# Kernel tuning notes

Hardware: AMD Instinct MI355X
Metric: run time of the kernel (lower is better)

The kernel has to match this reference:

```python
"""Two layers of a hybrid autoregressive decoder trunk with parallel gated token mixers.

Each layer l does the following:
  h  = x + 1/2 * SwiGLU_1(RMSNorm(x))                      (macaron half-step FFN, before mixing)
  u  = RMSNorm(h)
  P  = u @ W_in[l]   (one combined projection, columns partitioned into
        [diff q | diff k | diff v | swa q | swa k | swa v | mem q | 3 branch gates])
  A  = causal differential attention (8 heads, ALiBi, lambda-weighted difference of two softmax maps)
  Bw = causal sliding-window GQA (window 128, 8 q / 2 kv heads, ALiBi, learned per-head sinks), banded blocks
  C  = cross-attention from u into 256 memory tokens (4 heads)
  m  = sig(g_A)*(A W_A) + sig(g_B)*(Bw W_B) + sig(g_C)*(C W_C)   (per-channel gates from u)
  h  = h + m @ W_out[l]
  x  = h + 1/2 * SwiGLU_2(RMSNorm(h))                      (macaron half-step FFN, after mixing)
Output: RMSNorm(x) with a final gain.

Inputs: x (BATCH, SEQ, D_MODEL), mem (BATCH, MEM_LEN, D_MODEL), per-layer weights stacked on a
leading DEPTH axis. Output: (BATCH, SEQ, D_MODEL).
"""
import math
import jax, jax.numpy as jnp
from jax import lax
import numpy as np

D_MODEL = 1024
BATCH = 8
SEQ = 4096
DEPTH = 2

MEM_LEN = 256
BLOCK = 128
DIFF_HEADS = 8
DIFF_DK = 64
DIFF_DV = 2 * DIFF_DK
SWA_HEADS = 8
SWA_KV_HEADS = 2
SWA_HD = 64
WINDOW = 128
MEM_HEADS = 4
MEM_HD = 128
N_BRANCH = 3
D_FF = 2816
NEG_INF = -1e30
EPS = 1e-6

DIFF_QK_W = DIFF_HEADS * 2 * DIFF_DK
DIFF_V_W = DIFF_HEADS * DIFF_DV
SWA_Q_W = SWA_HEADS * SWA_HD
SWA_KV_W = SWA_KV_HEADS * SWA_HD
MEM_Q_W = MEM_HEADS * MEM_HD
GATE_W = N_BRANCH * D_MODEL
IN_SIZES = [DIFF_QK_W, DIFF_QK_W, DIFF_V_W, SWA_Q_W, SWA_KV_W, SWA_KV_W, MEM_Q_W, GATE_W]
IN_SPLITS = [int(v) for v in np.cumsum(IN_SIZES)[:-1]]
IN_W = int(sum(IN_SIZES))


def rms_norm(x, g):
    xf = x.astype(jnp.float32)
    y = xf * lax.rsqrt(jnp.mean(xf * xf, axis=-1, keepdims=True) + EPS)
    return (y * g.astype(jnp.float32)).astype(x.dtype)


def swiglu(x, wi, wo):
    a, b = jnp.split(x @ wi, 2, axis=-1)
    return (jax.nn.silu(a) * b) @ wo


def alibi_slopes(n):
    return jnp.asarray([2.0 ** (-8.0 * (i + 1) / n) for i in range(n)], dtype=jnp.float32)


def diff_attention(q, k, v, lam, slopes):
    """q,k: (B,S,H,2,DK); v: (B,S,H,DV); lam: scalar; causal, ALiBi on both maps."""
    B, S, H = q.shape[0], q.shape[1], q.shape[2]
    nb = S // BLOCK
    qb = q.reshape(B, nb, BLOCK, H, 2, DIFF_DK).transpose(1, 0, 3, 4, 2, 5)
    kt = k.transpose(0, 2, 3, 1, 4)
    vt = v.transpose(0, 2, 1, 3)
    pos_k = jnp.arange(S)
    scale = DIFF_DK ** -0.5

    def one_block(args):
        qblk, n = args
        s = jnp.einsum('bhmqd,bhmkd->bhmqk', qblk, kt).astype(jnp.float32) * scale
        dist = n * BLOCK + jnp.arange(BLOCK)[:, None] - pos_k[None, :]
        logits = s - slopes[None, :, None, None, None] * dist.astype(jnp.float32)
        logits = jnp.where(dist >= 0, logits, NEG_INF)
        p = jax.nn.softmax(logits, axis=-1)
        pd = p[:, :, 0] - lam * p[:, :, 1]
        return jnp.einsum('bhqk,bhkd->bhqd', pd.astype(v.dtype), vt)

    out = lax.map(one_block, (qb, jnp.arange(nb)))
    return out.transpose(1, 0, 3, 2, 4).reshape(B, S, H, DIFF_DV)


def swa_attention(q, k, v, sinks, slopes):
    """q: (B,S,H,HD); k,v: (B,S,KVH,HD); sinks: (H,). Banded blocks: each query block
    sees its own block and the previous one, masked to 0 <= t-s < WINDOW."""
    B, S = q.shape[0], q.shape[1]
    nb = S // BLOCK
    G = SWA_HEADS // SWA_KV_HEADS
    qb = q.reshape(B, nb, BLOCK, SWA_KV_HEADS, G, SWA_HD)
    kb = k.reshape(B, nb, BLOCK, SWA_KV_HEADS, SWA_HD)
    vb = v.reshape(B, nb, BLOCK, SWA_KV_HEADS, SWA_HD)

    def with_prev(t):
        prev = jnp.concatenate([jnp.zeros_like(t[:, :1]), t[:, :-1]], axis=1)
        return jnp.concatenate([prev, t], axis=2)

    kk, vv = with_prev(kb), with_prev(vb)
    s = jnp.einsum('bnqkgd,bnskd->bnkgqs', qb, kk).astype(jnp.float32) * (SWA_HD ** -0.5)
    qi = jnp.arange(BLOCK)
    sj = jnp.arange(2 * BLOCK)
    dist = qi[:, None] + BLOCK - sj[None, :]
    key_pos = jnp.arange(nb)[:, None] * BLOCK - BLOCK + sj[None, :]
    mask = ((dist >= 0) & (dist < WINDOW))[None] & (key_pos >= 0)[:, None, :]
    sl = slopes.reshape(SWA_KV_HEADS, G, 1, 1)
    logits = s - sl * dist.astype(jnp.float32)
    logits = jnp.where(mask[None, :, None, None], logits, NEG_INF)
    sink = jnp.broadcast_to(sinks.astype(jnp.float32).reshape(SWA_KV_HEADS, G, 1, 1),
                            logits.shape[:-1] + (1,))
    p = jax.nn.softmax(jnp.concatenate([logits, sink], axis=-1), axis=-1)[..., :-1]
    out = jnp.einsum('bnkgqs,bnskd->bnqkgd', p.astype(v.dtype), vv)
    return out.reshape(B, S, SWA_Q_W)


def memory_attention(q, mk, mv):
    """q: (B,S,MH,MHD); mk,mv: (B,M,MH,MHD). Memory is position-free and fully visible."""
    B, S = q.shape[0], q.shape[1]
    s = jnp.einsum('bshd,bmhd->bhsm', q, mk).astype(jnp.float32) * (MEM_HD ** -0.5)
    p = jax.nn.softmax(s, axis=-1)
    out = jnp.einsum('bhsm,bmhd->bshd', p.astype(mv.dtype), mv)
    return out.reshape(B, S, MEM_Q_W)


def setup_inputs(seed: int = 0) -> dict:
    key = jax.random.key(seed)
    ks = jax.random.split(key, 24)
    L, D, F = DEPTH, D_MODEL, D_FF

    def w(k, shape, fan_in):
        return jax.random.normal(k, shape, jnp.float32) * (fan_in ** -0.5)

    def gain(k, shape):
        return 1.0 + 0.01 * jax.random.normal(k, shape, jnp.float32)

    return {
        "x": jax.random.normal(ks[0], (BATCH, SEQ, D), jnp.float32),
        "mem": jax.random.normal(ks[1], (BATCH, MEM_LEN, D), jnp.float32),
        "ffn1_norm": gain(ks[2], (L, D)),
        "ffn1_wi": w(ks[3], (L, D, 2 * F), D),
        "ffn1_wo": w(ks[4], (L, F, D), F),
        "mix_norm": gain(ks[5], (L, D)),
        "w_in": w(ks[6], (L, D, IN_W), D),
        "diff_lambda": 0.1 * jax.random.normal(ks[7], (L, 4, DIFF_DK), jnp.float32),
        "diff_subnorm": gain(ks[8], (L, DIFF_DV)),
        "swa_sinks": 0.5 * jax.random.normal(ks[9], (L, SWA_HEADS), jnp.float32),
        "mem_norm": gain(ks[10], (L, D)),
        "w_mem_kv": w(ks[11], (L, D, 2 * MEM_Q_W), D),
        "w_br_diff": w(ks[12], (L, DIFF_V_W, D), DIFF_V_W),
        "w_br_swa": w(ks[13], (L, SWA_Q_W, D), SWA_Q_W),
        "w_br_mem": w(ks[14], (L, MEM_Q_W, D), MEM_Q_W),
        "w_out": w(ks[15], (L, D, D), D),
        "ffn2_norm": gain(ks[16], (L, D)),
        "ffn2_wi": w(ks[17], (L, D, 2 * F), D),
        "ffn2_wo": w(ks[18], (L, F, D), F),
        "final_norm": gain(ks[19], (D,)),
    }


def reference(x, mem, ffn1_norm, ffn1_wi, ffn1_wo, mix_norm, w_in, diff_lambda, diff_subnorm,
              swa_sinks, mem_norm, w_mem_kv, w_br_diff, w_br_swa, w_br_mem, w_out,
              ffn2_norm, ffn2_wi, ffn2_wo, final_norm):
    B, S = x.shape[0], x.shape[1]
    diff_slopes = alibi_slopes(DIFF_HEADS)
    swa_slopes = alibi_slopes(SWA_HEADS)
    for l in range(DEPTH):
        h = x + 0.5 * swiglu(rms_norm(x, ffn1_norm[l]), ffn1_wi[l], ffn1_wo[l])
        u = rms_norm(h, mix_norm[l])
        q_d, k_d, v_d, q_s, k_s, v_s, q_m, gates = jnp.split(u @ w_in[l], IN_SPLITS, axis=-1)
        lambda_init = 0.8 - 0.6 * math.exp(-0.3 * l)
        lp = diff_lambda[l].astype(jnp.float32)
        lam = jnp.exp(jnp.sum(lp[0] * lp[1])) - jnp.exp(jnp.sum(lp[2] * lp[3])) + lambda_init
        o_d = diff_attention(q_d.reshape(B, S, DIFF_HEADS, 2, DIFF_DK),
                             k_d.reshape(B, S, DIFF_HEADS, 2, DIFF_DK),
                             v_d.reshape(B, S, DIFF_HEADS, DIFF_DV), lam, diff_slopes)
        o_d = (rms_norm(o_d, diff_subnorm[l]) * (1.0 - lambda_init)).reshape(B, S, DIFF_V_W)
        o_s = swa_attention(q_s.reshape(B, S, SWA_HEADS, SWA_HD),
                            k_s.reshape(B, S, SWA_KV_HEADS, SWA_HD),
                            v_s.reshape(B, S, SWA_KV_HEADS, SWA_HD),
                            swa_sinks[l], swa_slopes)
        mk, mv = jnp.split(rms_norm(mem, mem_norm[l]) @ w_mem_kv[l], 2, axis=-1)
        M = mem.shape[1]
        o_m = memory_attention(q_m.reshape(B, S, MEM_HEADS, MEM_HD),
                               mk.reshape(B, M, MEM_HEADS, MEM_HD),
                               mv.reshape(B, M, MEM_HEADS, MEM_HD))
        g = jax.nn.sigmoid(gates).reshape(B, S, N_BRANCH, D_MODEL)
        merged = (g[:, :, 0] * (o_d @ w_br_diff[l])
                  + g[:, :, 1] * (o_s @ w_br_swa[l])
                  + g[:, :, 2] * (o_m @ w_br_mem[l]))
        h = h + merged @ w_out[l]
        x = h + 0.5 * swiglu(rms_norm(h, ffn2_norm[l]), ffn2_wi[l], ffn2_wo[l])
    return rms_norm(x, final_norm)
```

## Files before the change

### kernel.hip

```cpp
#include <hip/hip_runtime.h>
#include <hip/hip_cooperative_groups.h>
#include <cstdio>
#include <cstdint>
namespace cg = cooperative_groups;

#ifndef MK_N_LAUNCHES
#define MK_N_LAUNCHES 1
#endif

#ifndef AB_MASK
#define AB_MASK 255
#endif
#ifndef PROBE_SUB
#define PROBE_SUB 6
#endif
#ifndef PROBE_K
#define PROBE_K 0
#endif
#define LAS __attribute__((address_space(3)))
typedef unsigned short bf16_t;
typedef short bf16x8 __attribute__((ext_vector_type(8)));
typedef short s16x4 __attribute__((ext_vector_type(4)));
typedef float f32x4 __attribute__((ext_vector_type(4)));
typedef float f32x16 __attribute__((ext_vector_type(16)));
// ... 77 lines not shown
#define PG8_LDA(dst, b, h) do { _Pragma("unroll") for (int m = 0; m < 4; ++m) _Pragma("unroll") for (int k = 0; k < 2; ++k) dst[m][k] = *(const LAS bf16x8*)(lds + PG8_SA(b, h) + aoff + m * 2048 + k * 1024); } while (0)
#define PG8_LDB(dst, b, h) do { _Pragma("unroll") for (int n = 0; n < 2; ++n) _Pragma("unroll") for (int k = 0; k < 2; ++k) dst[n][k] = *(const LAS bf16x8*)(lds + PG8_SB(b, h) + boff + n * 2048 + k * 1024); } while (0)
#define PG8_MMA(ai, bj, At, Bt) do { __builtin_amdgcn_s_setprio(1); _Pragma("unroll") for (int m = 0; m < 4; ++m) _Pragma("unroll") for (int n = 0; n < 2; ++n) _Pragma("unroll") for (int k = 0; k < 2; ++k) \
        acc[ai][bj][m][n] = __builtin_amdgcn_mfma_f32_16x16x32_bf16(Bt[n][k], At[m][k], acc[ai][bj][m][n], 0, 0, 0); __builtin_amdgcn_s_setprio(0); } while (0)
#define PG8_WAIT_V(n) asm volatile("s_waitcnt vmcnt(" #n ")" ::: "memory")
#define PG8_WAIT_L(n) asm volatile("s_waitcnt lgkmcnt(" #n ")" ::: "memory")
#define PG8_BAR __builtin_amdgcn_s_barrier()
#define PG8_SCHED __builtin_amdgcn_sched_barrier(0)
    GUnit cur, nxt; int ui = 0;
    if (!S.next(0, cur)) return;
    f32x4 acc[2][2][4][2];
#pragma unroll
    for (int a = 0; a < 2; ++a)
#pragma unroll
        for (int b = 0; b < 2; ++b)
#pragma unroll
            for (int m = 0; m < 4; ++m)
#pragma unroll
                for (int n = 0; n < 2; ++n) acc[a][b][m][n] = (f32x4){0.f, 0.f, 0.f, 0.f};
    bf16x8 At[4][2], B0[2][2], B1[2][2];
    const char* cA = cur.A; const char* cB = cur.B;
    unsigned vAc = (unsigned)R0 * cur.lda + (unsigned)C0 * 2u, vBc = (unsigned)Rb0 * cur.ldb + (unsigned)C0 * 2u;
    size_t hAc = (size_t)HALF * cur.lda, hBc = (size_t)HALF * cur.ldb;
    PG8_STAGE(PG8_SB(0, 0), cB, vBc, hBc / 2); PG8_STAGE(PG8_SB(0, 1), cB + hBc, vBc, hBc / 2); PG8_STAGE(PG8_SA(0, 0), cA, vAc, hAc / 2); PG8_STAGE(PG8_SA(0, 1), cA + hAc, vAc, hAc / 2);
    if (wr == 1) PG8_BAR;
    PG8_WAIT_V(2); PG8_BAR;
    PG8_STAGE(PG8_SB(1, 0), cB + kstep, vBc, hBc / 2); PG8_STAGE(PG8_SA(1, 0), cA + kstep, vAc, hAc / 2); PG8_STAGE(PG8_SB(1, 1), cB + hBc + kstep, vBc, hBc / 2);
    PG8_WAIT_V(6); PG8_BAR;
    for (;;) {
        const bool has_next = S.next(ui + 1, nxt);
        if (!has_next) nxt = cur;
        const char* nA = nxt.A; const char* nB = nxt.B;
        unsigned vAn = vAc, vBn = vBc;
        if (Sched::VARLDA) vAn = (unsigned)R0 * nxt.lda + (unsigned)C0 * 2u;
        if (Sched::VARLDB) vBn = (unsigned)Rb0 * nxt.ldb + (unsigned)C0 * 2u;
        const size_t hAn = (size_t)HALF * nxt.lda, hBn = (size_t)HALF * nxt.ldb;
        const int nt = cur.nt;
        for (int t = 0; t < nt; t += 2) {
            const bool last = (t == nt - 2);
            const char* a1 = cA + (size_t)(t + 1) * kstep;
            const char* a2 = last ? nA : cA + (size_t)(t + 2) * kstep; const char* b2 = last ? nB : cB + (size_t)(t + 2) * kstep;
            const char* a3 = a2 + kstep; const char* b3 = b2 + kstep;
            const unsigned vA = (Sched::VARLDA && last) ? vAn : vAc, vB = (Sched::VARLDB && last) ? vBn : vBc;
            const size_t hA = last ? hAn : hAc, hB = last ? hBn : hBc;
            PG8_LDB(B0, 0, 0); PG8_LDB(B1, 0, 1); PG8_SCHED; PG8_LDA(At, 0, 0); PG8_STAGE(PG8_SA(1, 1), a1 + hAc, vAc, hAc / 2);
            PG8_WAIT_V(8); PG8_WAIT_L(0); PG8_BAR; PG8_MMA(0, 0, At, B0); PG8_MMA(0, 1, At, B1); PG8_BAR; PG8_SCHED;
            PG8_LDA(At, 0, 1); PG8_STAGE(PG8_SB(0, 0), b2, vB, hB / 2); PG8_STAGE(PG8_SB(0, 1), b2 + hB, vB, hB / 2); PG8_STAGE(PG8_SA(0, 0), a2, vA, hA / 2);
            PG8_WAIT_V(8); PG8_WAIT_L(0); PG8_BAR; PG8_MMA(1, 0, At, B0); PG8_MMA(1, 1, At, B1); PG8_BAR; PG8_SCHED;
            PG8_LDB(B0, 1, 0); PG8_LDB(B1, 1, 1); PG8_SCHED; PG8_LDA(At, 1, 0); PG8_STAGE(PG8_SA(0, 1), a2 + hA, vA, hA / 2);
            PG8_WAIT_V(8); PG8_WAIT_L(0); PG8_BAR; PG8_MMA(0, 0, At, B0); PG8_MMA(0, 1, At, B1); PG8_BAR; PG8_SCHED;
            PG8_LDA(At, 1, 1); PG8_STAGE(PG8_SB(1, 0), b3, vB, hB / 2); PG8_STAGE(PG8_SB(1, 1), b3 + hB, vB, hB / 2); PG8_STAGE(PG8_SA(1, 0), a3, vA, hA / 2);
            PG8_WAIT_V(8); PG8_WAIT_L(0); PG8_BAR; PG8_MMA(1, 0, At, B0); PG8_MMA(1, 1, At, B1); PG8_BAR; PG8_SCHED;
        }
        if (Epi::ALIGN) { if (wr == 0) PG8_BAR; }
        E(acc, cur, wr, wc, fr, fq, tid, lds);
        if (!has_next) break;
#pragma unroll
        for (int a = 0; a < 2; ++a)
#pragma unroll
            for (int b = 0; b < 2; ++b)
#pragma unroll
                for (int m = 0; m < 4; ++m)
#pragma unroll
                    for (int n = 0; n < 2; ++n) acc[a][b][m][n] = (f32x4){0.f, 0.f, 0.f, 0.f};
        cur = nxt; cA = nA; cB = nB; vAc = vAn; vBc = vBn; hAc = hAn; hBc = hBn; ++ui;
        if (Epi::ALIGN) { if (wr == 1) PG8_BAR; }
    }
    PG8_WAIT_V(0);
    if (!Epi::ALIGN) { if (wr == 0) PG8_BAR; }
    PG8_BAR;
#undef PG8_SA
#undef PG8_SB
#undef PG8_STAGE
#undef PG8_LDA
#undef PG8_LDB
#undef PG8_MMA
#undef PG8_WAIT_V
#undef PG8_WAIT_L
#undef PG8_BAR
#undef PG8_SCHED
}

struct EpiSwiglu {
    static constexpr bool PERM = true, ALIGN = false;
    bf16_t* O; const float* ssq;
    __device__ __forceinline__ void operator()(const f32x4 (&acc)[2][2][4][2], const GUnit& u, int wr, int wc, int fr, int fq, int tid, LAS unsigned char* lds) const {
        const int row0 = u.pm * BM + wr * 64 + fr, col0 = u.pn * 128 + wc * 32 + 8 * fq;
#pragma unroll
        for (int ai = 0; ai < 2; ++ai)
#pragma unroll
            for (int m = 0; m < 4; ++m) {
                bf16_t* rowp = O + (size_t)(row0 + ai * HALF + m * 16) * FF + col0;
                const float rs = rstd_of(ssq, row0 + ai * HALF + m * 16);
                float v[8];
#pragma unroll
                for (int n = 0; n < 2; ++n)
#pragma unroll
                    for (int j = 0; j < 4; ++j) { const float a = acc[ai][0][m][n][j] * rs, b = acc[ai][1][m][n][j] * rs; v[n * 4 + j] = a * sigm(a) * b; }
                u32x4 w; w.x = cvtpk(v[0], v[1]); w.y = cvtpk(v[2], v[3]); w.z = cvtpk(v[4], v[5]); w.w = cvtpk(v[6], v[7]);
                *(u32x4*)rowp = w;
            }
    }
};
struct EpiResidual {
    static constexpr bool PERM = true, ALIGN = true;
    const float* base32; const bf16_t* base16; bf16_t* out16; float* ssq; int mode;
    __device__ __forceinline__ void operator()(const f32x4 (&acc)[2][2][4][2], const GUnit& u, int wr, int wc, int fr, int fq, int tid, LAS unsigned char* lds) const {
        const float s = (mode == 0) ? 0.f : (mode == 1) ? 0.5f : 1.f;
        const int col0 = u.pn * BM + wc * 32 + 8 * fq;
        LAS float* Pl = (LAS float*)(lds + STAGE_BYTES);
        float qs[2][4];
#pragma unroll
        for (int ai = 0; ai < 2; ++ai) {
#pragma unroll
            for (int m = 0; m < 4; ++m) qs[ai][m] = 0.f;
            if (base32) {
                f32x4 bs[4][2][2];
#pragma unroll
                for (int m = 0; m < 4; ++m) { const size_t off = (size_t)(u.pm * BM + ai * HALF + wr * 64 + m * 16 + fr) * DM + col0;
#pragma unroll
                    for (int bj = 0; bj < 2; ++bj)
#pragma unroll
                        for (int n = 0; n < 2; ++n) bs[m][bj][n] = *(const f32x4*)(base32 + off + bj * HALF + n * 4); }
                asm volatile("" ::: "memory");
#pragma unroll
                for (int m = 0; m < 4; ++m) { const size_t off = (size_t)(u.pm * BM + ai * HALF + wr * 64 + m * 16 + fr) * DM + col0;
#pragma unroll
                    for (int bj = 0; bj < 2; ++bj) { const f32x4 v0 = bs[m][bj][0] + acc[ai][bj][m][0] * s, v1 = bs[m][bj][1] + acc[ai][bj][m][1] * s;
                        u32x4 w; w.x = cvtpk(v0[0], v0[1]); w.y = cvtpk(v0[2], v0[3]); w.z = cvtpk(v1[0], v1[1]); w.w = cvtpk(v1[2], v1[3]);
                        qs[ai][m] += ((v0[0] * v0[0] + v0[1] * v0[1]) + (v0[2] * v0[2] + v0[3] * v0[3])) + ((v1[0] * v1[0] + v1[1] * v1[1]) + (v1[2] * v1[2] + v1[3] * v1[3]));
                        *(u32x4*)(out16 + off + bj * HALF) = w; } }
            } else {
                u32x4 bs[4][2];
#pragma unroll
                for (int m = 0; m < 4; ++m) { const size_t off = (size_t)(u.pm * BM + ai * HALF + wr * 64 + m * 16 + fr) * DM + col0;
#pragma unroll
                    for (int bj = 0; bj < 2; ++bj) bs[m][bj] = *(const u32x4*)(base16 + off + bj * HALF); }
                asm volatile("" ::: "memory");
#pragma unroll
                for (int m = 0; m < 4; ++m) { const size_t off = (size_t)(u.pm * BM + ai * HALF + wr * 64 + m * 16 + fr) * DM + col0;
#pragma unroll
                    for (int bj = 0; bj < 2; ++bj) { const u32x4 b = bs[m][bj]; const f32x4 a0 = acc[ai][bj][m][0] * s, a1 = acc[ai][bj][m][1] * s;
                        const f32x4 v0 = (f32x4){bf_lo(b.x) + a0[0], bf_hi(b.x) + a0[1], bf_lo(b.y) + a0[2], bf_hi(b.y) + a0[3]}, v1 = (f32x4){bf_lo(b.z) + a1[0], bf_hi(b.z) + a1[1], bf_lo(b.w) + a1[2], bf_hi(b.w) + a1[3]};
                        u32x4 w; w.x = cvtpk(v0[0], v0[1]); w.y = cvtpk(v0[2], v0[3]); w.z = cvtpk(v1[0], v1[1]); w.w = cvtpk(v1[2], v1[3]);
                        qs[ai][m] += ((v0[0] * v0[0] + v0[1] * v0[1]) + (v0[2] * v0[2] + v0[3] * v0[3])) + ((v1[0] * v1[0] + v1[1] * v1[1]) + (v1[2] * v1[2] + v1[3] * v1[3]));
                        *(u32x4*)(out16 + off + bj * HALF) = w; } }
            }
            asm volatile("" ::: "memory");
        }
#pragma unroll
        for (int ai = 0; ai < 2; ++ai)
#pragma unroll
            for (int m = 0; m < 4; ++m) { float q = qs[ai][m]; q += __shfl_xor(q, 16); q += __shfl_xor(q, 32);
                if (fq == 0) Pl[(ai * HALF + wr * 64 + m * 16 + fr) * 4 + wc] = q; }
        asm volatile("s_waitcnt lgkmcnt(0)" ::: "memory"); __builtin_amdgcn_s_barrier(); asm volatile("" ::: "memory");
        if (tid < 256) { const f32x4 p = *(const LAS f32x4*)(Pl + tid * 4); ssq[(size_t)(u.pm * BM + tid) * 4 + u.pn] = (p.x + p.y) + (p.z + p.w); }
        asm volatile("s_waitcnt lgkmcnt(0)" ::: "memory"); __builtin_amdgcn_s_barrier(); asm volatile("" ::: "memory");
    }
};
struct EpiProj {
    static constexpr bool PERM = true, ALIGN = false;
    bf16_t* P; bf16_t* MKV; unsigned* KNP; const float* ssq;
    __device__ __forceinline__ void operator()(const f32x4 (&acc)[2][2][4][2], const GUnit& u, int wr, int wc, int fr, int fq, int tid, LAS unsigned char* lds) const {
        float sc = 1.f; bf16_t* base; size_t ld;
        if (u.kind == 0) { base = P; ld = PW; const int pn = u.pn; if (pn < 4 || pn == 12 || pn == 13) sc = SQ64; else if (pn == 15 || pn == 16) sc = SQ128; }
        else { base = MKV; ld = DM; }
        const int row0 = u.pm * BM + wr * 64 + fr, col0 = u.pn * BM + wc * 32 + 8 * fq;
        float mx0 = 0.f, mx1 = 0.f;
#pragma unroll
        for (int ai = 0; ai < 2; ++ai)
#pragma unroll
            for (int m = 0; m < 4; ++m) {
                bf16_t* rowp = base + (size_t)(row0 + ai * HALF + m * 16) * ld + col0;
                const float scr = (u.kind == 0) ? sc * rstd_of(ssq, row0 + ai * HALF + m * 16) : sc;
#pragma unroll
                for (int bj = 0; bj < 2; ++bj) { const f32x4 v0 = acc[ai][bj][m][0] * scr, v1 = acc[ai][bj][m][1] * scr;
                    u32x4 w; w.x = cvtpk(v0[0], v0[1]); w.y = cvtpk(v0[2], v0[3]); w.z = cvtpk(v1[0], v1[1]); w.w = cvtpk(v1[2], v1[3]);
                    *(u32x4*)(rowp + bj * HALF) = w;
                    float q = ((v0[0] * v0[0] + v0[1] * v0[1]) + (v0[2] * v0[2] + v0[3] * v0[3])) + ((v1[0] * v1[0] + v1[1] * v1[1]) + (v1[2] * v1[2] + v1[3] * v1[3]));
                    q += __shfl_xor(q, 16); q += __shfl_xor(q, 32);
                    if (bj == 0) mx0 = fmaxf(mx0, q); else mx1 = fmaxf(mx1, q); }
            }
        if (u.kind == 0 && u.pn >= 4 && u.pn < 8) {
#pragma unroll
            for (int o = 1; o < 16; o <<= 1) { mx0 = fmaxf(mx0, __shfl_xor(mx0, o)); mx1 = fmaxf(mx1, __shfl_xor(mx1, o)); }
            if ((tid & 63) == 0) { const int b = u.pm >> 4, h0 = (u.pn - 4) * 2;
                __hip_atomic_fetch_max(KNP + ((b * 8 + h0) * 2 + (wc >> 1)) * 2 + (wc & 1), __float_as_uint(mx0), __ATOMIC_RELAXED, __HIP_MEMORY_SCOPE_AGENT);
                __hip_atomic_fetch_max(KNP + ((b * 8 + h0 + 1) * 2 + (wc >> 1)) * 2 + (wc & 1), __float_as_uint(mx1), __ATOMIC_RELAXED, __HIP_MEMORY_SCOPE_AGENT); }
        }
    }
};
struct EpiBranch {
    static constexpr bool PERM = true, ALIGN = true;
    u32x4* G;
    bf16_t* MRG;
    const float* ssq;
    u32x4* PS;
    __device__ __forceinline__ void operator()(const f32x4 (&acc)[2][2][4][2], const GUnit& u, int wr, int wc, int fr, int fq, int tid, LAS unsigned char* lds) const {
        const int row0 = u.pm * BM + wr * 64 + fr, col0 = u.pn * BM + wc * 32 + 8 * fq;
        const __amdgpu_buffer_rsrc_t grs = __builtin_amdgcn_make_buffer_rsrc((void*)G, (short)0, 131072, 0x00020000);
        const __amdgpu_buffer_rsrc_t prs = __builtin_amdgcn_make_buffer_rsrc((void*)PS, (short)0, 131072, 0x00020000);
        if ((u.kind & 1) == 0) {
#pragma unroll
            for (int ai = 0; ai < 2; ++ai)
#pragma unroll
                for (int bj = 0; bj < 2; ++bj)
#pragma unroll
                    for (int m = 0; m < 4; ++m) { const float rs = rstd_of(ssq, row0 + ai * HALF + m * 16); const f32x4 a = acc[ai][bj][m][0] * rs, b = acc[ai][bj][m][1] * rs;
                        u32x4 w; w.x = cvtpk(sigm(a[0]), sigm(a[1])); w.y = cvtpk(sigm(a[2]), sigm(a[3])); w.z = cvtpk(sigm(b[0]), sigm(b[1])); w.w = cvtpk(sigm(b[2]), sigm(b[3]));
                        __builtin_amdgcn_raw_buffer_store_b128(w, grs, tid * 16, ((ai * 2 + bj) * 4 + m) * 8192, 0); }
        } else {
            const bool addp = u.kind > 1;
#pragma unroll
            for (int ai = 0; ai < 2; ++ai) {
                u32x4 g[2][4], o[2][4];
#pragma unroll
                for (int bj = 0; bj < 2; ++bj)
#pragma unroll
                    for (int m = 0; m < 4; ++m) { g[bj][m] = __builtin_amdgcn_raw_buffer_load_b128(grs, tid * 16, ((ai * 2 + bj) * 4 + m) * 8192, 0);
                        o[bj][m] = addp ? __builtin_amdgcn_raw_buffer_load_b128(prs, tid * 16, ((ai * 2 + bj) * 4 + m) * 8192, 0) : (u32x4){0u, 0u, 0u, 0u}; }
                asm volatile("" ::: "memory");
#pragma unroll
                for (int bj = 0; bj < 2; ++bj)
#pragma unroll
                    for (int m = 0; m < 4; ++m) {
                        bf16_t* p = MRG + (size_t)(row0 + ai * HALF + m * 16) * DM + col0 + bj * HALF;
                        const f32x4 a = acc[ai][bj][m][0], b = acc[ai][bj][m][1]; const u32x4 gg = g[bj][m], oo = o[bj][m];
                        float v[8] = {a[0] * bf_lo(gg.x), a[1] * bf_hi(gg.x), a[2] * bf_lo(gg.y), a[3] * bf_hi(gg.y), b[0] * bf_lo(gg.z), b[1] * bf_hi(gg.z), b[2] * bf_lo(gg.w), b[3] * bf_hi(gg.w)};
                        v[0] += bf_lo(oo.x); v[1] += bf_hi(oo.x); v[2] += bf_lo(oo.y); v[3] += bf_hi(oo.y); v[4] += bf_lo(oo.z); v[5] += bf_hi(oo.z); v[6] += bf_lo(oo.w); v[7] += bf_hi(oo.w);
                        u32x4 w; w.x = cvtpk(v[0], v[1]); w.y = cvtpk(v[2], v[3]); w.z = cvtpk(v[4], v[5]); w.w = cvtpk(v[6], v[7]);
                        if (u.kind == 5) *(u32x4*)p = w; else __builtin_amdgcn_raw_buffer_store_b128(w, prs, tid * 16, ((ai * 2 + bj) * 4 + m) * 8192, 0);
                    }
                asm volatile("" ::: "memory");
            }
        }
    }
};

struct SchedSimple {
    static constexpr bool VARLDA = false, VARLDB = false;
    TileOrder T; int G, c; const char* A; const char* B; unsigned lda, ldb; int nt;
    __device__ __forceinline__ bool next(int i, GUnit& u) const {
        const int L = i * G + c; if (L >= T.nwg) return false;
        int pm, pn; T.tile(L, pm, pn);
        u.A = A + (size_t)pm * BM * lda; u.B = B + (size_t)pn * BM * ldb; u.lda = lda; u.ldb = ldb; u.nt = nt; u.pm = pm; u.pn = pn; u.kind = 0; return true;
    }
// ... 352 lines not shown
#pragma unroll
    for (int j = 0; j < 4; ++j) { sa += (va[j].x * va[j].x + va[j].y * va[j].y) + (va[j].z * va[j].z + va[j].w * va[j].w); sb += (vb[j].x * vb[j].x + vb[j].y * vb[j].y) + (vb[j].z * vb[j].z + vb[j].w * vb[j].w); }
    const float ra = 1.0f / sqrtf(wave_sum(sa) * (1.f / DM) + EPS), rb = 1.0f / sqrtf(wave_sum(sb) * (1.f / DM) + EPS);
    u32x2* oa = (u32x2*)orow + lane; u32x2* ob = (u32x2*)(orow + stride) + lane;
#pragma unroll
    for (int j = 0; j < 4; ++j) { u32x2 w; w.x = cvtpk(va[j].x * ra, va[j].y * ra); w.y = cvtpk(va[j].z * ra, va[j].w * ra); oa[64 * j] = w;
        u32x2 w2; w2.x = cvtpk(vb[j].x * rb, vb[j].y * rb); w2.y = cvtpk(vb[j].z * rb, vb[j].w * rb); ob[64 * j] = w2; }
}
__device__ __forceinline__ void rms_row2_b16(const bf16_t* srow, bf16_t* orow, size_t stride, int lane) {
    const u32x4* xa = (const u32x4*)srow + lane; const u32x4* xb = (const u32x4*)(srow + stride) + lane;
    u32x4 va[2], vb[2]; float sa = 0.f, sb = 0.f;
#pragma unroll
    for (int j = 0; j < 2; ++j) { va[j] = xa[64 * j]; vb[j] = xb[64 * j]; }
    float fa[16], fb[16];
#pragma unroll
    for (int j = 0; j < 2; ++j) { fa[8*j] = bf_lo(va[j].x); fa[8*j+1] = bf_hi(va[j].x); fa[8*j+2] = bf_lo(va[j].y); fa[8*j+3] = bf_hi(va[j].y); fa[8*j+4] = bf_lo(va[j].z); fa[8*j+5] = bf_hi(va[j].z); fa[8*j+6] = bf_lo(va[j].w); fa[8*j+7] = bf_hi(va[j].w);
        fb[8*j] = bf_lo(vb[j].x); fb[8*j+1] = bf_hi(vb[j].x); fb[8*j+2] = bf_lo(vb[j].y); fb[8*j+3] = bf_hi(vb[j].y); fb[8*j+4] = bf_lo(vb[j].z); fb[8*j+5] = bf_hi(vb[j].z); fb[8*j+6] = bf_lo(vb[j].w); fb[8*j+7] = bf_hi(vb[j].w); }
#pragma unroll
    for (int i = 0; i < 16; ++i) { sa += fa[i] * fa[i]; sb += fb[i] * fb[i]; }
    const float ra = 1.0f / sqrtf(wave_sum(sa) * (1.f / DM) + EPS), rb = 1.0f / sqrtf(wave_sum(sb) * (1.f / DM) + EPS);
    u32x4* oa = (u32x4*)orow + lane; u32x4* ob = (u32x4*)(orow + stride) + lane;
#pragma unroll
    for (int j = 0; j < 2; ++j) { u32x4 w; w.x = cvtpk(fa[8*j] * ra, fa[8*j+1] * ra); w.y = cvtpk(fa[8*j+2] * ra, fa[8*j+3] * ra); w.z = cvtpk(fa[8*j+4] * ra, fa[8*j+5] * ra); w.w = cvtpk(fa[8*j+6] * ra, fa[8*j+7] * ra); oa[64 * j] = w;
        u32x4 w2; w2.x = cvtpk(fb[8*j] * rb, fb[8*j+1] * rb); w2.y = cvtpk(fb[8*j+2] * rb, fb[8*j+3] * rb); w2.z = cvtpk(fb[8*j+4] * rb, fb[8*j+5] * rb); w2.w = cvtpk(fb[8*j+6] * rb, fb[8*j+7] * rb); ob[64 * j] = w2; }
}
__device__ __forceinline__ void rms_row_b16_f32(const bf16_t* srow, float* orow, const float* g, int lane) {
    const u32x4* xa = (const u32x4*)srow + lane; u32x4 va[2]; float s = 0.f; float f[16];
#pragma unroll
    for (int j = 0; j < 2; ++j) va[j] = xa[64 * j];
#pragma unroll
    for (int j = 0; j < 2; ++j) { f[8*j] = bf_lo(va[j].x); f[8*j+1] = bf_hi(va[j].x); f[8*j+2] = bf_lo(va[j].y); f[8*j+3] = bf_hi(va[j].y); f[8*j+4] = bf_lo(va[j].z); f[8*j+5] = bf_hi(va[j].z); f[8*j+6] = bf_lo(va[j].w); f[8*j+7] = bf_hi(va[j].w); }
#pragma unroll
    for (int i = 0; i < 16; ++i) s += f[i] * f[i];
    const float rstd = 1.0f / sqrtf(wave_sum(s) * (1.f / DM) + EPS);
#pragma unroll
    for (int j = 0; j < 2; ++j) { const f32x4* gp = (const f32x4*)(g + 512 * j + 8 * lane); f32x4* op = (f32x4*)(orow + 512 * j + 8 * lane);
        const f32x4 g0 = gp[0], g1 = gp[1];
        op[0] = (f32x4){f[8*j] * rstd * g0[0], f[8*j+1] * rstd * g0[1], f[8*j+2] * rstd * g0[2], f[8*j+3] * rstd * g0[3]};
        op[1] = (f32x4){f[8*j+4] * rstd * g1[0], f[8*j+5] * rstd * g1[1], f[8*j+6] * rstd * g1[2], f[8*j+7] * rstd * g1[3]}; }
}
__device__ __forceinline__ void raw_row2_bf16(const float* xrow, bf16_t* orow, float* ssq4, size_t stride, size_t sstride, int lane) {
    const f32x4* xa = (const f32x4*)xrow + lane; const f32x4* xb = (const f32x4*)(xrow + stride) + lane;
    f32x4 va[4], vb[4]; float sa = 0.f, sb = 0.f;
#pragma unroll
    for (int j = 0; j < 4; ++j) { va[j] = xa[64 * j]; vb[j] = xb[64 * j]; }
#pragma unroll
    for (int j = 0; j < 4; ++j) { sa += (va[j].x * va[j].x + va[j].y * va[j].y) + (va[j].z * va[j].z + va[j].w * va[j].w); sb += (vb[j].x * vb[j].x + vb[j].y * vb[j].y) + (vb[j].z * vb[j].z + vb[j].w * vb[j].w); }
    sa = wave_sum(sa); sb = wave_sum(sb);
    u32x2* oa = (u32x2*)orow + lane; u32x2* ob = (u32x2*)(orow + stride) + lane;
#pragma unroll
    for (int j = 0; j < 4; ++j) { u32x2 w; w.x = cvtpk(va[j].x, va[j].y); w.y = cvtpk(va[j].z, va[j].w); oa[64 * j] = w;
        u32x2 w2; w2.x = cvtpk(vb[j].x, vb[j].y); w2.y = cvtpk(vb[j].z, vb[j].w); ob[64 * j] = w2; }
    if (lane == 0) { *(f32x4*)ssq4 = (f32x4){sa, 0.f, 0.f, 0.f}; *(f32x4*)(ssq4 + sstride) = (f32x4){sb, 0.f, 0.f, 0.f}; }
}
__device__ __forceinline__ void rms_row_f32(const float* xrow, float* orow, const float* g, int lane) {
    const f32x4* xr = (const f32x4*)xrow + lane; const f32x4* gr = (const f32x4*)g + lane;
    f32x4 v[4]; float s = 0.f;
#pragma unroll
    for (int j = 0; j < 4; ++j) { v[j] = xr[64 * j]; s += (v[j].x * v[j].x + v[j].y * v[j].y) + (v[j].z * v[j].z + v[j].w * v[j].w); }
    const float rstd = 1.0f / sqrtf(wave_sum(s) * (1.f / DM) + EPS);
    f32x4* o = (f32x4*)orow + lane;
#pragma unroll
    for (int j = 0; j < 4; ++j) o[64 * j] = v[j] * rstd * gr[64 * j];
}

constexpr int FA_NMAX = 8;
__device__ const unsigned char fa_cnt[32] = {8, 8, 8, 8, 8, 8, 8, 8, 8, 8, 8, 8, 8, 8, 8, 8, 8, 8, 8, 8, 8, 8, 8, 8, 8, 8, 8, 8, 8, 8, 8, 8};
__device__ const unsigned char fa_tab[32][FA_NMAX] = {
    {255, 171, 161, 136, 111, 89, 52, 16},
    {234, 223, 139, 129, 110, 88, 51, 15},
    {254, 235, 138, 109, 97, 87, 50, 14},
    {222, 203, 137, 108, 86, 65, 49, 13},
    {253, 232, 204, 162, 120, 82, 48, 12},
    {221, 200, 172, 130, 119, 81, 47, 11},
    {252, 173, 168, 118, 98, 80, 46, 10},
    {236, 220, 145, 117, 95, 79, 45, 9},
    {251, 237, 144, 116, 94, 78, 44, 8},
    {219, 205, 143, 115, 93, 77, 43, 7},
    {250, 206, 142, 114, 92, 76, 42, 6},
    {218, 174, 141, 113, 91, 75, 41, 5},
    {249, 175, 140, 112, 90, 74, 40, 4},
    {238, 217, 195, 151, 126, 73, 39, 3},
    {248, 239, 163, 150, 125, 72, 38, 2},
    {216, 207, 149, 131, 124, 71, 37, 1},
    {247, 224, 208, 148, 123, 99, 70, 36},
    {226, 215, 176, 147, 122, 85, 57, 24},
    {246, 194, 177, 146, 121, 84, 56, 23},
    {240, 229, 214, 192, 156, 106, 63, 35},
    {245, 241, 197, 160, 155, 105, 62, 34},
    {213, 209, 165, 154, 128, 104, 61, 33},
    {244, 179, 153, 133, 103, 60, 31, 22},
    {212, 178, 152, 127, 107, 96, 69, 28},
    {243, 230, 181, 158, 102, 59, 30, 21},
    {211, 198, 180, 157, 101, 58, 29, 20},
    {242, 228, 202, 187, 166, 68, 64, 27},
    {210, 196, 186, 170, 134, 67, 32, 26},
    {233, 231, 191, 185, 164, 66, 25, 0},
    {225, 201, 199, 190, 184, 132, 55, 19},
    {193, 189, 183, 169, 167, 100, 54, 18},
    {227, 188, 182, 159, 135, 83, 53, 17}
};
__device__ __forceinline__ void attention_phase(const Args& a, unsigned char* ws, int l, LAS unsigned char* ldsu, int vcu0, int G, const int tid, const int dry) {
    LAS char* lds = (LAS char*)ldsu;
    const int lane = tid & 63, r32 = lane & 31, hi = lane >> 5; const int wid = __builtin_amdgcn_readfirstlane(tid >> 6);
    bf16_t* P = (bf16_t*)(ws + WS_P); const bf16_t* MKV = (const bf16_t*)(ws + WS_MKV);
    const float linit = 0.8f - 0.6f * expf(-0.3f * (float)l);
// ... 46 lines not shown
        if (!(dry && !(PROBE_SUB & 2))) for (int i = 0; i < 4; ++i) {
            const int id = vcu * 4 + i, qblk = id & 63, kvh = (id >> 6) & 1, b = id >> 7;
            const int g = wid >> 1, rg = wid & 1, head = kvh * 4 + g;
            const int q0 = qblk * 64; const size_t rowb = (size_t)b * SEQ;
            const int kstart = q0 - 128, t0 = kstart < 0 ? (-kstart) / 64 : 0;
            const float slope2 = exp2f(-(float)(head + 1)) * LOG2E;
            const bf16_t* Qw = P + (rowb + q0 + 32 * rg) * PW + C_QS + head * 64;
            const bf16_t* Kg = P + rowb * PW + C_KS + kvh * 64; const bf16_t* Vg = P + rowb * PW + C_VS + kvh * 64;
            f32x16 o[2];
            fa::flash_core<64, 64, 64, 1>(lds, Qw, PW, Kg, PW, Vg, PW, kstart, t0, 3, 0, q0 + 32 * rg + r32, slope2, sinks[head] * LOG2E, 1.f, o, tid);
            fa::store_o<2>(P + (rowb + q0 + 32 * rg) * PW + C_QS + head * 64, PW, o, r32, hi, dry);
        }
        if (!(dry && !(PROBE_SUB & 4))) for (int i = 0; i < 2; ++i) {
            const int id = vcu * 2 + i, qblk = id & 15, mh = (id >> 4) & 3, b = id >> 6;
            const size_t rowb = (size_t)b * SEQ + qblk * 256 + 32 * wid;
            const bf16_t* Qw = P + rowb * PW + C_QM + mh * 128;
            const bf16_t* Kg = MKV + (size_t)b * MEMLEN * DM + mh * 128; const bf16_t* Vg = Kg + 512;
            f32x16 o[4];
            fa::flash_core<128, 128, 128, 2>(lds, Qw, PW, Kg, DM, Vg, DM, 0, 0, 4, 0, 0, 0.f, -1e30f, 0.f, o, tid);
            fa::store_o<4>(P + rowb * PW + C_QM + mh * 128, PW, o, r32, hi, dry);
        }
    }
}

__global__ void __launch_bounds__(NWAVES * 64, 2) mega_fwd(Args args) {
    extern __shared__ __attribute__((aligned(16))) unsigned char lds_raw[];
    LAS unsigned char* lds = (LAS unsigned char*)lds_raw;
    const int G = gridDim.x, bx = blockIdx.x;
    const int vcu = (G % 8 == 0) ? (bx % 8) * (G / 8) + bx / 8 : bx;
    const int NGW = G * NWAVES;
    const int lo = args.ph_lo, hi = args.ph_hi;
    volatile LAS unsigned* bst = (volatile LAS unsigned*)(lds + LDS_BYTES - 64);
    if (threadIdx.x < 2) bst[threadIdx.x] = 0u;
    __syncthreads();
    XcdBarrier bar = xcd_barrier_post((unsigned*)args.ws, bst);
    int second = 0;
    for (int p = lo; p < hi;) {
        if (p > lo) { if (hi > 1000000) cg::this_grid().sync(); xcd_barrier(bar); }
        int tid = threadIdx.x; asm volatile("" : "+v"(tid));
        unsigned char* ws = args.ws; asm volatile("" : "+s"(ws));
        const int lane = tid & 63; const int wave = __builtin_amdgcn_readfirstlane(tid >> 6);
        const int gw = vcu * NWAVES + wave;
        bf16_t* XN = (bf16_t*)(ws + WS_XN); bf16_t* MN = (bf16_t*)(ws + WS_MN); bf16_t* MKV = (bf16_t*)(ws + WS_MKV); bf16_t* P = (bf16_t*)(ws + WS_P); bf16_t* ACT = P; bf16_t* MRG = (bf16_t*)(ws + WS_MRG);
        unsigned char* const wsw1 = ws + (WS_XN - WS_W);
        if (p == 0) {
            convert_weights(args, ws, 0, lds, gw, NGW, wave, lane);
            convert_weights(args, wsw1, 1, lds, gw, NGW, wave, lane);
            for (int m = gw; m < M; m += 2 * NGW) raw_row2_bf16(args.in[0] + (size_t)m * DM, (bf16_t*)args.out + (size_t)m * DM, (float*)(ws + WS_SSQ) + (size_t)m * 4, (size_t)NGW * DM, (size_t)NGW * 4, lane);
            for (int m = gw; m < MR; m += NGW) rms_row_bf16(args.in[1] + (size_t)m * DM, MN + (size_t)m * DM, lane);
            __syncthreads();
            ++p; second = 0; continue;
        }
        if (p == N_PHASES_K - 1) {
            for (int m = gw; m < M; m += NGW) rms_row_b16_f32(MRG + (size_t)m * DM, args.out + (size_t)m * DM, args.in[19], lane);
            ++p; continue;
        }
        const int l = (p - 1) / 8, k = (p - 1) % 8;
        const int dry = 0;
        unsigned char* const wsl = (l == 0) ? ws : wsw1;
        bf16_t* const XS = (bf16_t*)args.out;
        float* const SSQ = (float*)(ws + WS_SSQ);
        if ((AB_MASK & 1) && (k == 0 || k == 6)) {
            pg8::SchedSimple S; S.T.init(M / 256, 2 * FF / 256); S.G = G; S.c = bx; S.A = (const char*)XS; S.B = (const char*)(wsl + (k == 0 ? W_FFN1I : W_FFN2I)); S.lda = 2048; S.ldb = 2048; S.nt = 16;
            pg8::EpiSwiglu E{ACT, SSQ + (size_t)(k == 0 ? 3 * l : 3 * l + 2) * M * 4};
            pg8::gemm_phase(lds, S, E, tid);
        } else if ((AB_MASK & 2) && (k == 1 || k == 7 || k == 5)) {
            pg8::SchedSimple S; S.T.init(M / 256, DM / 256); S.G = G; S.c = bx;
            if (k == 5) { S.A = (const char*)MRG; S.B = (const char*)(wsl + W_OUT); S.lda = 2048; S.ldb = 2048; S.nt = 16; }
            else { S.A = (const char*)ACT; S.B = (const char*)(wsl + (k == 1 ? W_FFN1O : W_FFN2O)); S.lda = FF * 2; S.ldb = FF * 2; S.nt = FF / 64; }
            pg8::EpiResidual E{nullptr, XS, (l == DEPTH - 1 && k == 7) ? MRG : XS, SSQ + (size_t)(3 * l + (k == 1 ? 1 : k == 5 ? 2 : 3)) * M * 4, k == 5 ? 2 : 1};
            pg8::gemm_phase(lds, S, E, tid);
        } else if ((AB_MASK & 4) && k == 2) {
            pg8::SchedProj S; S.T.init(M / 256, PW / 256); S.G = G; S.c = bx; S.XN = (const char*)XS; S.WIN = (const char*)(wsl + W_IN); S.MN = (const char*)MN; S.WMKV = (const char*)(wsl + W_MKV);
            pg8::EpiProj E{P, MKV, (unsigned*)(ws + WS_KNP) + l * 256, SSQ + (size_t)(3 * l + 1) * M * 4};
            pg8::gemm_phase(lds, S, E, tid);
        } else if ((AB_MASK & 8) && k == 3) {
            attention_phase(args, ws, l, lds, vcu, G, tid, dry);
        } else if ((AB_MASK & 16) && k == 4) {
            pg8::SchedBranch S; S.T.init(M / 256, DM / 256); S.G = G; S.c = bx; S.XN = (const char*)XS; S.P = (const char*)P; S.WG = (const char*)(wsl + W_G);
            S.WBD = (const char*)(wsl + W_BRD); S.WBS = (const char*)(wsl + W_BRS); S.WBM = (const char*)(wsl + W_BRM);
            pg8::EpiBranch E{(u32x4*)(ws + WS_G + (size_t)bx * 131072), MRG, SSQ + (size_t)(3 * l + 1) * M * 4, (u32x4*)((unsigned char*)args.out + 64 * MiB + (size_t)bx * 131072)};
            pg8::gemm_phase(lds, S, E, tid);
        }
        if (dry) second = 1; else { second = 0; ++p; }
    }
}

constexpr int N_PHASES = 1 + DEPTH * 8 + 1;

extern "C" void kernel_launch(void* const* d_in, const int* in_sizes, int n_in, void* d_out, int out_size, void* d_ws, size_t ws_size, hipStream_t stream) {
    static int grid = 0;
    if (grid == 0) {
        if (n_in != 20 || out_size != M * DM || ws_size < WS_END) { fprintf(stderr, "kernel_launch: unexpected problem (n_in %d, out %d, ws %zu < %zu)\n", n_in, out_size, ws_size, (size_t)WS_END); grid = -1; return; }
        int dev = 0, cus = 0, per_cu = 0;
        hipGetDevice(&dev); hipDeviceGetAttribute(&cus, hipDeviceAttributeMultiprocessorCount, dev);
        if (hipFuncSetAttribute((const void*)mega_fwd, hipFuncAttributeMaxDynamicSharedMemorySize, LDS_BYTES) != hipSuccess) { fprintf(stderr, "kernel_launch: hipFuncSetAttribute failed\n"); grid = -1; return; }
        hipOccupancyMaxActiveBlocksPerMultiprocessor(&per_cu, (const void*)mega_fwd, NWAVES * 64, LDS_BYTES);
        (void)hipGetLastError();
        if (per_cu < 1) { fprintf(stderr, "kernel_launch: occupancy query says %d blocks per CU\n", per_cu); per_cu = 1; }
        grid = cus;
    }
    if (grid < 0) return;
    if (hipMemsetAsync(d_ws, 0, 65536, stream) != hipSuccess) { fprintf(stderr, "kernel_launch: hipMemsetAsync failed\n"); return; }
    Args a{};
    for (int i = 0; i < 20; ++i) a.in[i] = (const float*)d_in[i];
    a.out = (float*)d_out; a.ws = (unsigned char*)d_ws;
#if MK_N_LAUNCHES == 1
// ... 9 lines not shown
```

Baseline: 4.888 ms.

## Always align epilogue barriers, gate K-norm shuffles, batch final RMSNorm rows

The per-epilogue ALIGN flag is removed, so every GEMM epilogue now uses the staggered barrier pattern (wave row 0 before the epilogue, wave row 1 after) that only residual and branch epilogues used before. In the projection epilogue the cross-lane shuffle reductions for row maxima now run only for K-column tiles, not for every tile. The final RMSNorm loads four rows per wave before reducing them, which exposes more memory-level parallelism. The uniform barrier pattern can change overlap for the SwiGLU and projection GEMMs, and the four-row loop assumes M is a multiple of 4*NGW.

```diff
diff --git a/kernel.hip b/kernel.hip
--- a/kernel.hip
+++ b/kernel.hip
@@ -153,7 +153,7 @@
             PG8_LDA(At, 1, 1); PG8_STAGE(PG8_SB(1, 0), b3, vB, hB / 2); PG8_STAGE(PG8_SB(1, 1), b3 + hB, vB, hB / 2); PG8_STAGE(PG8_SA(1, 0), a3, vA, hA / 2);
             PG8_WAIT_V(8); PG8_WAIT_L(0); PG8_BAR; PG8_MMA(1, 0, At, B0); PG8_MMA(1, 1, At, B1); PG8_BAR; PG8_SCHED;
         }
-        if (Epi::ALIGN) { if (wr == 0) PG8_BAR; }
+        if (wr == 0) PG8_BAR;
         E(acc, cur, wr, wc, fr, fq, tid, lds);
         if (!has_next) break;
 #pragma unroll
@@ -165,10 +165,9 @@
 #pragma unroll
                     for (int n = 0; n < 2; ++n) acc[a][b][m][n] = (f32x4){0.f, 0.f, 0.f, 0.f};
         cur = nxt; cA = nA; cB = nB; vAc = vAn; vBc = vBn; hAc = hAn; hBc = hBn; ++ui;
-        if (Epi::ALIGN) { if (wr == 1) PG8_BAR; }
+        if (wr == 1) PG8_BAR;
     }
     PG8_WAIT_V(0);
-    if (!Epi::ALIGN) { if (wr == 0) PG8_BAR; }
     PG8_BAR;
 #undef PG8_SA
 #undef PG8_SB
@@ -183,7 +182,7 @@
 }
 
 struct EpiSwiglu {
-    static constexpr bool PERM = true, ALIGN = false;
+    static constexpr bool PERM = true;
     bf16_t* O; const float* ssq;
     __device__ __forceinline__ void operator()(const f32x4 (&acc)[2][2][4][2], const GUnit& u, int wr, int wc, int fr, int fq, int tid, LAS unsigned char* lds) const {
         const int row0 = u.pm * BM + wr * 64 + fr, col0 = u.pn * 128 + wc * 32 + 8 * fq;
@@ -204,7 +203,7 @@
     }
 };
 struct EpiResidual {
-    static constexpr bool PERM = true, ALIGN = true;
+    static constexpr bool PERM = true;
     const float* base32; const bf16_t* base16; bf16_t* out16; float* ssq; int mode;
     __device__ __forceinline__ void operator()(const f32x4 (&acc)[2][2][4][2], const GUnit& u, int wr, int wc, int fr, int fq, int tid, LAS unsigned char* lds) const {
         const float s = (mode == 0) ? 0.f : (mode == 1) ? 0.5f : 1.f;
@@ -260,13 +259,14 @@
     }
 };
 struct EpiProj {
-    static constexpr bool PERM = true, ALIGN = false;
+    static constexpr bool PERM = true;
     bf16_t* P; bf16_t* MKV; unsigned* KNP; const float* ssq;
     __device__ __forceinline__ void operator()(const f32x4 (&acc)[2][2][4][2], const GUnit& u, int wr, int wc, int fr, int fq, int tid, LAS unsigned char* lds) const {
         float sc = 1.f; bf16_t* base; size_t ld;
         if (u.kind == 0) { base = P; ld = PW; const int pn = u.pn; if (pn < 4 || pn == 12 || pn == 13) sc = SQ64; else if (pn == 15 || pn == 16) sc = SQ128; }
         else { base = MKV; ld = DM; }
         const int row0 = u.pm * BM + wr * 64 + fr, col0 = u.pn * BM + wc * 32 + 8 * fq;
+        const bool isk = (u.kind == 0 && u.pn >= 4 && u.pn < 8);
         float mx0 = 0.f, mx1 = 0.f;
 #pragma unroll
         for (int ai = 0; ai < 2; ++ai)
@@ -279,8 +279,7 @@
                     u32x4 w; w.x = cvtpk(v0[0], v0[1]); w.y = cvtpk(v0[2], v0[3]); w.z = cvtpk(v1[0], v1[1]); w.w = cvtpk(v1[2], v1[3]);
                     *(u32x4*)(rowp + bj * HALF) = w;
                     float q = ((v0[0] * v0[0] + v0[1] * v0[1]) + (v0[2] * v0[2] + v0[3] * v0[3])) + ((v1[0] * v1[0] + v1[1] * v1[1]) + (v1[2] * v1[2] + v1[3] * v1[3]));
-                    q += __shfl_xor(q, 16); q += __shfl_xor(q, 32);
-                    if (bj == 0) mx0 = fmaxf(mx0, q); else mx1 = fmaxf(mx1, q); }
+                    if (isk) { q += __shfl_xor(q, 16); q += __shfl_xor(q, 32); if (bj == 0) mx0 = fmaxf(mx0, q); else mx1 = fmaxf(mx1, q); } }
             }
         if (u.kind == 0 && u.pn >= 4 && u.pn < 8) {
 #pragma unroll
@@ -292,7 +291,7 @@
     }
 };
 struct EpiBranch {
-    static constexpr bool PERM = true, ALIGN = true;
+    static constexpr bool PERM = true;
     u32x4* G;
     bf16_t* MRG;
     const float* ssq;
@@ -751,6 +750,29 @@
     for (int j = 0; j < 4; ++j) { u32x2 w; w.x = cvtpk(va[j].x, va[j].y); w.y = cvtpk(va[j].z, va[j].w); oa[64 * j] = w;
         u32x2 w2; w2.x = cvtpk(vb[j].x, vb[j].y); w2.y = cvtpk(vb[j].z, vb[j].w); ob[64 * j] = w2; }
     if (lane == 0) { *(f32x4*)ssq4 = (f32x4){sa, 0.f, 0.f, 0.f}; *(f32x4*)(ssq4 + sstride) = (f32x4){sb, 0.f, 0.f, 0.f}; }
+}
+__device__ __forceinline__ void rms_row4_b16_f32(const bf16_t* srow, float* orow, size_t stride, const float* g, int lane) {
+    u32x4 v[4][2];
+#pragma unroll
+    for (int r = 0; r < 4; ++r)
+#pragma unroll
+        for (int j = 0; j < 2; ++j) v[r][j] = ((const u32x4*)(srow + r * stride) + lane)[64 * j];
+    f32x4 gg[2][2];
+#pragma unroll
+    for (int j = 0; j < 2; ++j) { const f32x4* gp = (const f32x4*)(g + 512 * j + 8 * lane); gg[j][0] = gp[0]; gg[j][1] = gp[1]; }
+#pragma unroll
+    for (int r = 0; r < 4; ++r) {
+        float f[16]; float s = 0.f;
+#pragma unroll
+        for (int j = 0; j < 2; ++j) { const u32x4 w = v[r][j]; f[8*j] = bf_lo(w.x); f[8*j+1] = bf_hi(w.x); f[8*j+2] = bf_lo(w.y); f[8*j+3] = bf_hi(w.y); f[8*j+4] = bf_lo(w.z); f[8*j+5] = bf_hi(w.z); f[8*j+6] = bf_lo(w.w); f[8*j+7] = bf_hi(w.w); }
+#pragma unroll
+        for (int i = 0; i < 16; ++i) s += f[i] * f[i];
+        const float rstd = 1.0f / sqrtf(wave_sum(s) * (1.f / DM) + EPS);
+#pragma unroll
+        for (int j = 0; j < 2; ++j) { f32x4* op = (f32x4*)(orow + r * stride + 512 * j + 8 * lane);
+            op[0] = (f32x4){f[8*j] * rstd * gg[j][0][0], f[8*j+1] * rstd * gg[j][0][1], f[8*j+2] * rstd * gg[j][0][2], f[8*j+3] * rstd * gg[j][0][3]};
+            op[1] = (f32x4){f[8*j+4] * rstd * gg[j][1][0], f[8*j+5] * rstd * gg[j][1][1], f[8*j+6] * rstd * gg[j][1][2], f[8*j+7] * rstd * gg[j][1][3]}; }
+    }
 }
 __device__ __forceinline__ void rms_row_f32(const float* xrow, float* orow, const float* g, int lane) {
     const f32x4* xr = (const f32x4*)xrow + lane; const f32x4* gr = (const f32x4*)g + lane;
@@ -903,7 +925,7 @@
             ++p; second = 0; continue;
         }
         if (p == N_PHASES_K - 1) {
-            for (int m = gw; m < M; m += NGW) rms_row_b16_f32(MRG + (size_t)m * DM, args.out + (size_t)m * DM, args.in[19], lane);
+            for (int m = gw; m < M; m += 4 * NGW) rms_row4_b16_f32(MRG + (size_t)m * DM, args.out + (size_t)m * DM, (size_t)NGW * DM, args.in[19], lane);
             ++p; continue;
         }
         const int l = (p - 1) / 8, k = (p - 1) % 8;
```

Result: faster. 4.629 ms (-5.3%).
